# Kernel optimization log

Hardware: AMD Instinct MI355X
Metric: run time of the kernel (lower is better)

Reference implementation:

```python
import math
import jax, jax.numpy as jnp
from jax import lax
import numpy as np

D_MODEL = 1024
BATCH = 8
SEQ = 4096
DEPTH = 4
DEC_BATCH = 8
DEC_SEQ = 16
PAST_LEN = 2048

CHUNK = 64
EPS = 1e-6
N_AB = (DEPTH + 1) // 2
N_C = DEPTH // 2
DN_HEADS = 8
DN_DK = 64
DN_DV = 64
CONV_W = 4
DN_QKV = DN_HEADS * (2 * DN_DK + DN_DV)
GLA_HEADS = 8
GLA_DK = 32
GLA_DV = 64
GLA_RANK = 16
GLA_NORMALIZER = 16.0
AB_SIZES = (DN_HEADS * DN_DK, DN_HEADS * DN_DK, DN_HEADS * DN_DV,
            DN_HEADS, DN_HEADS, DN_HEADS * DN_DV,
            GLA_HEADS * GLA_DK, GLA_HEADS * GLA_DK, GLA_HEADS * GLA_DV,
            GLA_RANK, GLA_HEADS * GLA_DV)
AB_IN = sum(AB_SIZES)
AB_MIX = DN_HEADS * DN_DV + GLA_HEADS * GLA_DV
C_HEADS = 16
C_HD = 64
C_BAND_CHUNKS = 8
C_PAST = C_BAND_CHUNKS * CHUNK
C_BAND = C_PAST + CHUNK
MAX_REL = 128
D_FF = ((8 * D_MODEL // 3 + 255) // 256) * 256


def _rmsnorm(x, g):
    xf = x.astype(jnp.float32)
    y = xf * lax.rsqrt(jnp.mean(xf * xf, axis=-1, keepdims=True) + EPS)
    return (y * g.astype(jnp.float32)).astype(x.dtype)


def _l2norm(x):
    return x * lax.rsqrt(jnp.sum(x * x, axis=-1, keepdims=True) + EPS)


def _split(x, sizes):
    return jnp.split(x, [int(s) for s in np.cumsum(sizes)[:-1]], axis=-1)


def _causal_conv(x, buf, w):
    L = x.shape[1]
    xp = jnp.concatenate([buf.astype(x.dtype), x], axis=1)
    y = xp[:, 0:L] * w[0]
    for i in range(1, CONV_W):
        y = y + xp[:, i:i + L] * w[i]
    return jax.nn.silu(y), xp[:, L:]


def _chunks(x, c):
    b, l, h = x.shape[:3]
    x = x.reshape((b, l // c, c, h) + tuple(x.shape[3:]))
    return jnp.moveaxis(x, (1, 3), (0, 2))


def _unchunks(o):
    n, b, h, c, d = o.shape
    return jnp.moveaxis(o, (0, 2), (1, 3)).reshape(b, n * c, h, d)


def _gated_delta(q, k, v, g, beta, s0):
    L = q.shape[1]
    c = min(CHUNK, L)
    causal = jnp.tril(jnp.ones((c, c), dtype=bool))
    strict = jnp.tril(jnp.ones((c, c), dtype=bool), -1)
    eye = jnp.eye(c, dtype=jnp.float32)

    def step(s, inp):
        qc, kc, vc, gc, bc = inp
        gcum = jnp.cumsum(gc, axis=-1)
        decay = jnp.exp(jnp.where(causal, gcum[..., :, None] - gcum[..., None, :], -jnp.inf))
        kb = kc * bc[..., None]
        a = jnp.where(strict, jnp.einsum('bhid,bhjd->bhij', kb, kc) * decay, 0.0)
        rhs = jnp.concatenate([vc * bc[..., None], kb * jnp.exp(gcum)[..., None]], axis=-1)
        sol = lax.linalg.triangular_solve(eye + a, rhs, left_side=True, lower=True)
        dv = vc.shape[-1]
        u, wk = sol[..., :dv], sol[..., dv:]
        v_new = u - jnp.einsum('bhcd,bhde->bhce', wk, s)
        o = (jnp.einsum('bhcd,bhde->bhce', qc * jnp.exp(gcum)[..., None], s)
             + jnp.einsum('bhij,bhje->bhie', jnp.einsum('bhid,bhjd->bhij', qc, kc) * decay, v_new))
        glast = gcum[..., -1:]
        s = (s * jnp.exp(glast)[..., None]
             + jnp.einsum('bhcd,bhce->bhde', kc * jnp.exp(glast - gcum)[..., None], v_new))
        return s, o

    xs = (_chunks(q, c), _chunks(k, c), _chunks(v, c), _chunks(g, c), _chunks(beta, c))
    s, o = lax.scan(step, s0.astype(jnp.float32), xs)
    return _unchunks(o), s


def _gla(q, k, v, gk, s0):
    L = q.shape[1]
    c = min(CHUNK, L)
    causal = jnp.tril(jnp.ones((c, c), dtype=bool))

    def step(s, inp):
        qc, kc, vc, gc = inp
        b = jnp.cumsum(gc, axis=2)
        o_inter = jnp.einsum('bhcd,bhde->bhce', qc * jnp.exp(b), s)
        diff = b[:, :, :, None, :] - b[:, :, None, :, :]
        decay = jnp.exp(jnp.where(causal[:, :, None], diff, -jnp.inf))
        a = jnp.einsum('bhid,bhjd,bhijd->bhij', qc, kc, decay)
        o = o_inter + jnp.einsum('bhij,bhje->bhie', a, vc)
        blast = b[:, :, -1:, :]
        s = (s * jnp.exp(blast[:, :, 0, :])[..., None]
             + jnp.einsum('bhcd,bhce->bhde', kc * jnp.exp(blast - b), vc))
        return s, o

    xs = (_chunks(q, c), _chunks(k, c), _chunks(v, c), _chunks(gk, c))
    s, o = lax.scan(step, s0.astype(jnp.float32), xs)
    return _unchunks(o), s


def _ab_mixer(h, conv_buf, dn_s0, gla_s0, w_in, conv_w, a_log, dt_bias, dn_onorm,
              gk_w2, gk_b, gla_onorm, w_out):
    B, L, _ = h.shape
    f32 = jnp.float32
    proj = h @ w_in
    qkv_raw, dn_a, dn_b, dn_gate, gla_q, gla_k, gla_v, gla_lr, gla_gate = _split(
        proj, (DN_QKV,) + AB_SIZES[3:])
    qkv, conv_new = _causal_conv(qkv_raw, conv_buf, conv_w)
    dq, dk, dv = _split(qkv, (DN_HEADS * DN_DK, DN_HEADS * DN_DK, DN_HEADS * DN_DV))
    q = _l2norm(dq.reshape(B, L, DN_HEADS, DN_DK).astype(f32)) * (DN_DK ** -0.5)
    k = _l2norm(dk.reshape(B, L, DN_HEADS, DN_DK).astype(f32))
    v = dv.reshape(B, L, DN_HEADS, DN_DV).astype(f32)
    beta = jax.nn.sigmoid(dn_b.astype(f32))
    g = -jnp.exp(a_log.astype(f32)) * jax.nn.softplus(dn_a.astype(f32) + dt_bias.astype(f32))
    o_dn, dn_s = _gated_delta(q, k, v, g, beta, dn_s0)
    o_dn = _rmsnorm(o_dn, dn_onorm) * jax.nn.silu(dn_gate.reshape(B, L, DN_HEADS, DN_DV).astype(f32))
    q2 = gla_q.reshape(B, L, GLA_HEADS, GLA_DK).astype(f32) * (GLA_DK ** -0.5)
    k2 = gla_k.reshape(B, L, GLA_HEADS, GLA_DK).astype(f32)
    v2 = gla_v.reshape(B, L, GLA_HEADS, GLA_DV).astype(f32)
    glog = jax.nn.log_sigmoid((gla_lr @ gk_w2 + gk_b).astype(f32)) / GLA_NORMALIZER
    glog = glog.reshape(B, L, GLA_HEADS, GLA_DK)
    o_gla, gla_s = _gla(q2, k2, v2, glog, gla_s0)
    o_gla = _rmsnorm(o_gla, gla_onorm) * jax.nn.silu(gla_gate.reshape(B, L, GLA_HEADS, GLA_DV).astype(f32))
    o = jnp.concatenate([o_dn.reshape(B, L, -1), o_gla.reshape(B, L, -1)], axis=-1).astype(h.dtype)
    return o @ w_out, conv_new, dn_s, gla_s


def _rel_bias(table, rel):
    return table[:, jnp.clip(rel, -MAX_REL, MAX_REL) + MAX_REL].astype(jnp.float32)


def _band_attn_prompt(q, k, v, table):
    B, L, H, hd = q.shape
    n = L // CHUNK
    zpad = jnp.zeros((B, C_PAST, H, hd), k.dtype)
    kp = jnp.concatenate([zpad, k], axis=1)
    vp = jnp.concatenate([zpad, v], axis=1)
    qi = jnp.arange(CHUNK)
    kj = jnp.arange(C_BAND)
    bias = _rel_bias(table, qi[:, None] + C_PAST - kj[None, :])
    qc = jnp.moveaxis(q.reshape(B, n, CHUNK, H, hd), 1, 0)

    def one(args):
        c, qb = args
        kb = lax.dynamic_slice_in_dim(kp, c * CHUNK, C_BAND, axis=1)
        vb = lax.dynamic_slice_in_dim(vp, c * CHUNK, C_BAND, axis=1)
        valid = (c * CHUNK - C_PAST + kj) >= 0
        s = jnp.einsum('bqhd,bkhd->bhqk', qb, kb).astype(jnp.float32) * (hd ** -0.5) + bias
        p = jax.nn.softmax(jnp.where(valid, s, -jnp.inf), axis=-1).astype(vb.dtype)
        return jnp.einsum('bhqk,bkhd->bqhd', p, vb)

    o = lax.map(one, (jnp.arange(n), qc))
    return jnp.moveaxis(o, 0, 1).reshape(B, L, H * hd)


def _band_attn_sample(q, k, v, k_cache, v_cache, table):
    B, L, H, hd = q.shape
    nc = k_cache.shape[1]
    kk = jnp.concatenate([k_cache.astype(k.dtype), k], axis=1)
    vv = jnp.concatenate([v_cache.astype(v.dtype), v], axis=1)
    qpos = PAST_LEN + jnp.arange(L)
    kpos = jnp.concatenate([PAST_LEN - nc + jnp.arange(nc), PAST_LEN + jnp.arange(L)])
    bias = _rel_bias(table, qpos[:, None] - kpos[None, :])
    qch = qpos // CHUNK
    kch = kpos // CHUNK
    valid = (kch[None, :] <= qch[:, None]) & (kch[None, :] >= qch[:, None] - C_BAND_CHUNKS)
    s = jnp.einsum('bqhd,bkhd->bhqk', q, kk).astype(jnp.float32) * (hd ** -0.5) + bias
    p = jax.nn.softmax(jnp.where(valid, s, -jnp.inf), axis=-1).astype(vv.dtype)
    return jnp.einsum('bhqk,bkhd->bqhd', p, vv).reshape(B, L, H * hd)


def _swiglu(h, w_gu, w_down):
    gate, up = jnp.split(h @ w_gu, 2, axis=-1)
    return (jax.nn.silu(gate) * up) @ w_down


def _trunk(x, conv0, dn0, gla0, ck, cv, w, prompt):
    B, L, _ = x.shape
    convs, dns, glas, ks, vs = [], [], [], [], []
    for layer in range(DEPTH):
        i = layer // 2
        if layer % 2 == 0:
            h = _rmsnorm(x, w['ab_norm'][i])
            y, cb, sd, sg = _ab_mixer(h, conv0[i], dn0[i], gla0[i], w['ab_w_in'][i], w['dn_conv_w'][i],
                                      w['dn_a_log'][i], w['dn_dt_bias'][i], w['dn_out_norm'][i],
                                      w['gla_gk_w2'][i], w['gla_gk_b'][i], w['gla_out_norm'][i],
                                      w['ab_w_out'][i])
            convs.append(cb)
            dns.append(sd)
            glas.append(sg)
        else:
            h = _rmsnorm(x, w['c_norm'][i])
            q, k, v = jnp.split(h @ w['c_w_qkv'][i], 3, axis=-1)
            q = q.reshape(B, L, C_HEADS, C_HD)
            k = k.reshape(B, L, C_HEADS, C_HD)
            v = v.reshape(B, L, C_HEADS, C_HD)
            if prompt:
                o = _band_attn_prompt(q, k, v, w['c_rel_bias'][i])
                rows = min(C_PAST, L)
                ks.append(k[:, L - rows:])
                vs.append(v[:, L - rows:])
            else:
                o = _band_attn_sample(q, k, v, ck[i], cv[i], w['c_rel_bias'][i])
                ks.append(k)
                vs.append(v)
            y = o.astype(x.dtype) @ w['c_w_out'][i]
        x = x + y.astype(x.dtype)
        x = x + _swiglu(_rmsnorm(x, w['ffn_norm'][layer]), w['ffn_w_gu'][layer],
                        w['ffn_w_down'][layer]).astype(x.dtype)
    y_out = _rmsnorm(x, w['final_norm'])
    dt = x.dtype
    return (y_out, jnp.stack(convs).astype(dt), jnp.stack(dns).astype(dt), jnp.stack(glas).astype(dt),
            jnp.stack(ks).astype(dt), jnp.stack(vs).astype(dt))


def setup_inputs(seed: int = 0) -> dict:
    key = jax.random.key(seed)
    ks = jax.random.split(key, 32)
# ... rest of the reference not shown
```

## Files before the change

### kernel.hip

```cpp
#include <hip/hip_runtime.h>
#include <hip/hip_cooperative_groups.h>
#include <cstdio>
#include <cstdint>
namespace cg = cooperative_groups;

#ifndef MK_MULTI
#define MK_MULTI 0
#endif

#ifndef REP_MIX
#define REP_MIX 1
#endif
#ifndef REP_ATT
#define REP_ATT 1
#endif
#ifndef REP_PRO
#define REP_PRO 1
#endif
#ifndef REP_PROJ
#define REP_PROJ 1
#endif
#define LAS __attribute__((address_space(3)))
#define GAS __attribute__((address_space(1)))
typedef unsigned short bf16_t;
// ... 111 lines not shown
    f32x4 acc[2][2][4][2];
#pragma unroll
    for (int a = 0; a < 2; ++a)
#pragma unroll
        for (int b = 0; b < 2; ++b)
#pragma unroll
            for (int m = 0; m < 4; ++m)
#pragma unroll
                for (int n = 0; n < 2; ++n) acc[a][b][m][n] = (f32x4){0.f, 0.f, 0.f, 0.f};
    bf16x8 At[4][2], B0[2][2], B1[2][2];
    const char* cA = (const char*)g.A + (size_t)cur.pm * tstep; const char* cB = (const char*)g.Bt + (size_t)cur.pn * tstep;
    if constexpr (SP2) {
        PG8_STAGE(PG8_SB(0, 0), cB, voffB); PG8_STAGE(PG8_SB(0, 1), cB + hstep, voffB); PG8_STAGE(PG8_SA(0, 0), cA, voffA); PG8_STAGE(PG8_SA(0, 1), cA + hstep, voffA);
        if (wr == 1) PG8_BAR;
        PG8_WAIT_V(2); PG8_BAR;
        PG8_STAGE(PG8_SB(1, 0), cB + kstep, voffB); PG8_STAGE(PG8_SA(1, 0), cA + kstep, voffA); PG8_STAGE(PG8_SB(1, 1), cB + hstep + kstep, voffB);
        PG8_WAIT_V(6); PG8_BAR;
    } else {
        PG8_STAGE(PG8_SB(0, 0), cB, voffB); PG8_STAGE(PG8_SA(0, 0), cA, voffA); PG8_STAGE(PG8_SB(0, 1), cB + hstep, voffB); PG8_STAGE(PG8_SA(0, 1), cA + hstep, voffA);
        if (wr == 1) PG8_BAR;
        PG8_WAIT_V(4); PG8_BAR;
        PG8_STAGE(PG8_SB(1, 0), cB + kstep, voffB); PG8_STAGE(PG8_SA(1, 0), cA + kstep, voffA); PG8_STAGE(PG8_SB(1, 1), cB + hstep + kstep, voffB);
        PG8_WAIT_V(6); PG8_BAR;
    }
    for (;;) {
        const bool has_next = S.next(ui + 1, nxt);
        const char* nA = has_next ? (const char*)g.A + (size_t)nxt.pm * tstep : cA; const char* nB = has_next ? (const char*)g.Bt + (size_t)nxt.pn * tstep : cB;
        for (int t = 0; t < nt; t += 2) {
            const bool last = (t == nt - 2);
            const char* a1 = cA + (size_t)(t + 1) * kstep;
            const char* a2 = last ? nA : cA + (size_t)(t + 2) * kstep; const char* b2 = last ? nB : cB + (size_t)(t + 2) * kstep;
            const char* a3 = a2 + kstep; const char* b3 = b2 + kstep;
            if constexpr (SP2) {
            PG8_LDB(B0, 0, 0); PG8_LDB(B1, 0, 1); PG8_SCHED; PG8_LDA(At, 0, 0); PG8_STAGE(PG8_SA(1, 1), a1 + hstep, voffA);
            PG8_WAIT_V(8); PG8_WAIT_L(0); PG8_BAR; PG8_MMA(0, 0, At, B0); PG8_MMA(0, 1, At, B1); PG8_BAR; PG8_SCHED;
            PG8_LDA(At, 0, 1); PG8_STAGE(PG8_SB(0, 0), b2, voffB); PG8_STAGE(PG8_SB(0, 1), b2 + hstep, voffB); PG8_STAGE(PG8_SA(0, 0), a2, voffA);
            PG8_WAIT_V(8); PG8_WAIT_L(0); PG8_BAR; PG8_MMA(1, 0, At, B0); PG8_MMA(1, 1, At, B1); PG8_BAR; PG8_SCHED;
            PG8_LDB(B0, 1, 0); PG8_LDB(B1, 1, 1); PG8_SCHED; PG8_LDA(At, 1, 0); PG8_STAGE(PG8_SA(0, 1), a2 + hstep, voffA);
            PG8_WAIT_V(8); PG8_WAIT_L(0); PG8_BAR; PG8_MMA(0, 0, At, B0); PG8_MMA(0, 1, At, B1); PG8_BAR; PG8_SCHED;
            PG8_LDA(At, 1, 1); PG8_STAGE(PG8_SB(1, 0), b3, voffB); PG8_STAGE(PG8_SB(1, 1), b3 + hstep, voffB); PG8_STAGE(PG8_SA(1, 0), a3, voffA);
            PG8_WAIT_V(8); PG8_WAIT_L(0); PG8_BAR; PG8_MMA(1, 0, At, B0); PG8_MMA(1, 1, At, B1); PG8_BAR; PG8_SCHED;
            } else {
            PG8_LDB(B0, 0, 0); PG8_SCHED; PG8_LDA(At, 0, 0); PG8_STAGE(PG8_SA(1, 1), a1 + hstep, voffA);
            PG8_WAIT_L(8); PG8_BAR; PG8_WAIT_L(0); PG8_MMA(0, 0, At, B0); PG8_BAR; PG8_SCHED;
            PG8_LDB(B1, 0, 1); PG8_STAGE(PG8_SB(0, 0), b2, voffB);
            PG8_BAR; PG8_WAIT_L(0); PG8_MMA(0, 1, At, B1); PG8_BAR;
            PG8_LDA(At, 0, 1); PG8_STAGE(PG8_SA(0, 0), a2, voffA);
            PG8_BAR; PG8_WAIT_L(0); PG8_MMA(1, 0, At, B0); PG8_BAR; PG8_SCHED;
            PG8_STAGE(PG8_SB(0, 1), b2 + hstep, voffB);
            PG8_WAIT_V(6); PG8_BAR; PG8_MMA(1, 1, At, B1); PG8_BAR;
            PG8_LDB(B0, 1, 0); PG8_SCHED; PG8_LDA(At, 1, 0); PG8_STAGE(PG8_SA(0, 1), a2 + hstep, voffA);
            PG8_WAIT_L(8); PG8_BAR; PG8_WAIT_L(0); PG8_MMA(0, 0, At, B0); PG8_BAR; PG8_SCHED;
            PG8_LDB(B1, 1, 1); PG8_STAGE(PG8_SB(1, 0), b3, voffB);
            PG8_BAR; PG8_WAIT_L(0); PG8_MMA(0, 1, At, B1); PG8_BAR;
            PG8_LDA(At, 1, 1); PG8_STAGE(PG8_SA(1, 0), a3, voffA);
            PG8_BAR; PG8_WAIT_L(0); PG8_MMA(1, 0, At, B0); PG8_BAR; PG8_SCHED;
            PG8_STAGE(PG8_SB(1, 1), b3 + hstep, voffB);
            PG8_WAIT_V(6); PG8_BAR; PG8_MMA(1, 1, At, B1); PG8_BAR;
            }
        }
        if constexpr (ALIGN_EPI) { if (wr == 0) PG8_BAR; }
        E(acc, cur, wr, wc, fr, fq);
        if (!has_next) break;
#pragma unroll
        for (int a = 0; a < 2; ++a)
#pragma unroll
            for (int b = 0; b < 2; ++b)
#pragma unroll
                for (int m = 0; m < 4; ++m)
#pragma unroll
                    for (int n = 0; n < 2; ++n) acc[a][b][m][n] = (f32x4){0.f, 0.f, 0.f, 0.f};
        cur = nxt; cA = nA; cB = nB; ++ui;
        if constexpr (ALIGN_EPI) { if (wr == 1) PG8_BAR; }
    }
    PG8_WAIT_V(0);
    if constexpr (!ALIGN_EPI) { if (wr == 0) PG8_BAR; }
    PG8_BAR;
#undef PG8_SA
#undef PG8_SB
#undef PG8_STAGE
#undef PG8_LDA
#undef PG8_LDB
#undef PG8_MMA
#undef PG8_WAIT_V
#undef PG8_WAIT_L
#undef PG8_BAR
#undef PG8_SCHED
}
}

struct EpiArgs {
    GAS bf16_t* out; const GAS float* ssp; GAS float* gates; GAS float* o0; GAS float* o1; GAS float* o2; GAS float* o3;
    const GAS float* base_p; const GAS float* base_s; GAS float* X; GAS bf16_t* Xb; GAS float* ssp_out;
};
__device__ __forceinline__ float row_rstd(const GAS float* ssp, int row) {
    const GAS f32x4* p = (const GAS f32x4*)(ssp + (size_t)row * 16);
    const f32x4 a = p[0], b = p[1], c = p[2], d = p[3];
    const float s = ((a[0] + a[1]) + (a[2] + a[3])) + ((b[0] + b[1]) + (b[2] + b[3])) + ((c[0] + c[1]) + (c[2] + c[3])) + ((d[0] + d[1]) + (d[2] + d[3]));
    return rsqrtf(s * (1.0f / 1024.0f) + EPS);
}
template <int MODE, bool SMALL>
__device__ __forceinline__ float epi_apply(const EpiArgs& a, int row, int g32, int fq, f32x4 v0, f32x4 v1, float rstd) {
    const int c0 = 32 * g32 + 8 * fq;
    if constexpr (MODE == 0) {
        if (g32 >= ABIN / 32) return 0.f;
        v0 *= rstd; v1 *= rstd;
        u32x4 w; w.x = pk2(v0[0], v0[1]); w.y = pk2(v0[2], v0[3]); w.z = pk2(v1[0], v1[1]); w.w = pk2(v1[2], v1[3]);
        *(GAS u32x4*)(a.out + (size_t)row * ABIN + c0) = w;
        if (g32 == 48 && fq < 2) { GAS float* gp = a.gates + (size_t)row * 32 + 8 * fq; *(GAS f32x4*)gp = v0; *(GAS f32x4*)(gp + 4) = v1; }
        if (g32 == 96 && fq >= 2) { GAS float* gp = a.gates + (size_t)row * 32 + 16 + 8 * (fq - 2); *(GAS f32x4*)gp = v0; *(GAS f32x4*)(gp + 4) = v1; }
        if (c0 < DNQKV) {
            if constexpr (!SMALL) { const int t = row & (SEQ - 1), b = row >> 12; if (t >= SEQ - 3) { GAS float* d = a.o0 + (size_t)(b * 3 + (t - (SEQ - 3))) * DNQKV + c0; *(GAS f32x4*)d = v0; *(GAS f32x4*)(d + 4) = v1; } }
            else { const int r = row - TP, t = r & 15, b = r >> 4; if (t >= SSEQ - 3) { GAS float* d = a.o1 + (size_t)(b * 3 + (t - (SSEQ - 3))) * DNQKV + c0; *(GAS f32x4*)d = v0; *(GAS f32x4*)(d + 4) = v1; } }
        }
        return 0.f;
    } else if constexpr (MODE == 1) {
        v0 *= rstd; v1 *= rstd;
        u32x4 w; w.x = pk2(v0[0], v0[1]); w.y = pk2(v0[2], v0[3]); w.z = pk2(v1[0], v1[1]); w.w = pk2(v1[2], v1[3]);
        *(GAS u32x4*)(a.out + (size_t)row * NQKV + c0) = w;
        if (c0 >= 1024) {
            const int isv = c0 >= 2048, cc = c0 - 1024 - 1024 * isv;
            if constexpr (!SMALL) { const int t = row & (SEQ - 1), b = row >> 12; if (t >= SEQ - 512) { GAS float* d = a.o0 + (size_t)isv * (O_CVP - O_CKP) + (size_t)(b * 512 + (t - (SEQ - 512))) * 1024 + cc; *(GAS f32x4*)d = v0; *(GAS f32x4*)(d + 4) = v1; } }
            else { const int r = row - TP; GAS float* d = a.o2 + (size_t)isv * (O_CVS - O_CKS) + (size_t)r * 1024 + cc; *(GAS f32x4*)d = v0; *(GAS f32x4*)(d + 4) = v1; }
        }
        return 0.f;
    } else if constexpr (MODE == 2) {
        const GAS float* bp = SMALL ? a.base_s + (size_t)(row - TP) * DM + c0 : a.base_p + (size_t)row * DM + c0;
        const f32x4 x0 = *(const GAS f32x4*)bp + v0, x1 = *(const GAS f32x4*)(bp + 4) + v1;
        GAS float* xp = a.X + (size_t)row * DM + c0; *(GAS f32x4*)xp = x0; *(GAS f32x4*)(xp + 4) = x1;
        u32x4 w; w.x = pk2(x0[0], x0[1]); w.y = pk2(x0[2], x0[3]); w.z = pk2(x1[0], x1[1]); w.w = pk2(x1[2], x1[3]);
        *(GAS u32x4*)(a.Xb + (size_t)row * DM + c0) = w;
        return ((x0[0] * x0[0] + x0[1] * x0[1]) + (x0[2] * x0[2] + x0[3] * x0[3])) + ((x1[0] * x1[0] + x1[1] * x1[1]) + (x1[2] * x1[2] + x1[3] * x1[3]));
    } else {
        v0 *= rstd; v1 *= rstd;
        float h[4];
#pragma unroll
        for (int j = 0; j < 4; ++j) h[j] = silu_f(v0[j]) * v1[j];
        u32x2 w; w.x = pk2(h[0], h[1]); w.y = pk2(h[2], h[3]);
        *(GAS u32x2*)(a.out + (size_t)row * DFF + 16 * g32 + 4 * fq) = w;
        return 0.f;
    }
}
constexpr int EA_OFF = 131072 + 512;
__device__ __forceinline__ EpiArgs load_ea(const LAS unsigned long long* ap) {
    EpiArgs a;
    a.out = (GAS bf16_t*)ap[0]; a.ssp = (const GAS float*)ap[1]; a.gates = (GAS float*)ap[2]; a.o0 = (GAS float*)ap[3]; a.o1 = (GAS float*)ap[4]; a.o2 = (GAS float*)ap[5]; a.o3 = (GAS float*)ap[6];
    a.base_p = (const GAS float*)ap[7]; a.base_s = (const GAS float*)ap[8]; a.X = (GAS float*)ap[9]; a.Xb = (GAS bf16_t*)ap[10]; a.ssp_out = (GAS float*)ap[11];
    return a;
}
template <int MODE> struct Epi {
    const LAS unsigned long long* ap;
    __device__ __forceinline__ void operator()(const f32x4 (&acc)[2][2][4][2], const pg8::Unit& u, int wr, int wc, int fr, int fq) const {
        const EpiArgs a = load_ea(ap);
#pragma unroll
        for (int ai = 0; ai < 2; ++ai)
#pragma unroll
            for (int m = 0; m < 4; ++m) {
                const int row = u.pm * 256 + ai * 128 + wr * 64 + m * 16 + fr;
                float rstd = 1.f; if constexpr (MODE != 2) rstd = row_rstd(a.ssp, row);
                float ss = 0.f;
#pragma unroll
                for (int bj = 0; bj < 2; ++bj) { const int g32 = (u.pn * 256 + bj * 128 + wc * 32) >> 5; ss += epi_apply<MODE, false>(a, row, g32, fq, acc[ai][bj][m][0], acc[ai][bj][m][1], rstd); }
                if constexpr (MODE == 2) { ss += __shfl_xor(ss, 16); ss += __shfl_xor(ss, 32); if (fq == 0) a.ssp_out[(size_t)row * 16 + u.pn * 4 + wc] = ss; }
            }
    }
};

template <int MODE>
__device__ __forceinline__ void small_gemm(const bf16_t* A, const bf16_t* Bt, int Npos, int K, const LAS unsigned long long* eap, LAS unsigned char* lds, int wg, int G, int wid, int lane) {
    const int fr = lane & 15, fq = lane >> 4, ncg = (MODE == 0 ? (ABIN + 63) / 64 : Npos / 64), nunits = (TS / 16) * ncg, KW = K / 8;
    LAS f32x4* part = (LAS f32x4*)lds;
    for (int u = wg; u < nunits; u += G) {
        const int rb = u % (TS / 16), cgp = u / (TS / 16), r0 = TP + rb * 16, p0 = cgp * 64;
        f32x4 acc[4];
#pragma unroll
        for (int f = 0; f < 4; ++f) acc[f] = (f32x4){0.f, 0.f, 0.f, 0.f};
        const bf16_t* ap = A + (size_t)(r0 + fr) * K + wid * KW + 8 * fq;
        const bf16_t* bp = Bt + (size_t)(p0 + fr) * K + wid * KW + 8 * fq;
        for (int k0 = 0; k0 < KW; k0 += 32) {
            const bf16x8 av = *(const bf16x8*)(ap + k0);
            bf16x8 wv[4];
#pragma unroll
            for (int f = 0; f < 4; ++f) wv[f] = *(const bf16x8*)(bp + (size_t)(16 * f) * K + k0);
#pragma unroll
            for (int f = 0; f < 4; ++f) acc[f] = __builtin_amdgcn_mfma_f32_16x16x32_bf16(wv[f], av, acc[f], 0, 0, 0);
        }
#pragma unroll
        for (int f = 0; f < 4; ++f) part[(wid * 4 + f) * 64 + lane] = acc[f];
        __syncthreads();
        if (wid == 0) {
#pragma unroll
            for (int w = 1; w < 8; ++w)
#pragma unroll
                for (int f = 0; f < 4; ++f) acc[f] += part[(w * 4 + f) * 64 + lane];
            const int row = r0 + fr;
            const EpiArgs a = load_ea(eap);
            float rstd = 1.f; if constexpr (MODE != 2) rstd = row_rstd(a.ssp, row);
            float ss = 0.f;
#pragma unroll
            for (int gq = 0; gq < 2; ++gq) ss += epi_apply<MODE, true>(a, row, (p0 >> 5) + gq, fq, acc[2 * gq], acc[2 * gq + 1], rstd);
            if constexpr (MODE == 2) { ss += __shfl_xor(ss, 16); ss += __shfl_xor(ss, 32); if (fq == 0) a.ssp_out[(size_t)row * 16 + cgp] = ss; }
        }
        __syncthreads();
    }
}

__device__ __forceinline__ void transpose_item(const float* W, int K, int Nsrc, int gu, const float* gamma, bf16_t* WT, LAS float* scr, int item, int npb, int lane) {
    const int kb = item / npb, nb = item % npb, k0 = 64 * kb, p0 = 32 * nb;
    const int cl = p0 + pg8::perm32(lane & 31);
    int src = cl; if (gu) src = ((cl >> 2) & 1) * DFF + 4 * (cl >> 3) + (cl & 3);
    const bool valid = src < Nsrc;
#pragma unroll 8
    for (int i = 0; i < 32; ++i) { const int kk = 2 * i + (lane >> 5); float v = 0.f; if (valid) { v = W[(size_t)(k0 + kk) * Nsrc + src]; if (gamma) v *= gamma[k0 + kk]; } scr[kk * 33 + (lane & 31)] = v; }
    asm volatile("s_waitcnt lgkmcnt(0)" ::: "memory");
    const int c = lane & 7;
#pragma unroll
    for (int j = 0; j < 4; ++j) { const int n = (lane >> 3) + 8 * j; const LAS float* s = scr + (8 * c) * 33 + n;
        u32x4 o; o.x = pk2(s[0 * 33], s[1 * 33]); o.y = pk2(s[2 * 33], s[3 * 33]); o.z = pk2(s[4 * 33], s[5 * 33]); o.w = pk2(s[6 * 33], s[7 * 33]);
        *(u32x4*)(WT + (size_t)(p0 + n) * K + k0 + 8 * c) = o; }
    asm volatile("s_waitcnt lgkmcnt(0)" ::: "memory");
}
__device__ __forceinline__ void convert_matrix(const float* W, int K, int Nsrc, int Npos, int gu, const float* gamma, bf16_t* WT, LAS float* scr, int gw, int ngw, int lane) {
    const int npb = Npos / 32, nitems = (K / 64) * npb;
    for (int it = gw; it < nitems; it += ngw) transpose_item(W, K, Nsrc, gu, gamma, WT, scr, it, npb, lane);
}
__device__ __forceinline__ void convert_mats(const Params& P, LAS unsigned char* lds, int m_lo, int m_hi, int gw, int ngw, int wid, int lane) {
    LAS float* scr = (LAS float*)(lds + wid * 8704);
    unsigned char* ws = P.ws;
    for (int mi = m_lo; mi < m_hi; ++mi) {
        int type, idx;
        if (mi < 4) { type = (mi == 0) ? 0 : (mi == 1) ? 1 : (mi == 2) ? 4 : 5; idx = 0; }
        else { const int r = mi - 4, grp = r >> 2, q = r & 3;
            if (q >= 2) { type = q + 2; idx = grp + 1; } else if (grp == 1) { type = q; idx = 1; } else { type = 2 + q; idx = grp >> 1; } }
        const float* W; const float* gamma = nullptr; bf16_t* WT; int K = 1024, Nsrc, Npos, gu = 0;
        if (type == 0) { W = P.in[8] + (size_t)idx * 1024 * ABIN; gamma = P.in[7] + idx * 1024; WT = (bf16_t*)(ws + WS_WIN + idx * SZ_WIN); Nsrc = ABIN; Npos = ABPAD; }
        else if (type == 1) { W = P.in[16] + (size_t)idx * 1024 * 1024; WT = (bf16_t*)(ws + WS_WOUT + idx * SZ_W1K); Nsrc = 1024; Npos = 1024; }
        else if (type == 2) { W = P.in[18] + (size_t)idx * 1024 * NQKV; gamma = P.in[17] + idx * 1024; WT = (bf16_t*)(ws + WS_WQKV + idx * SZ_WQKV); Nsrc = NQKV; Npos = NQKV; }
        else if (type == 3) { W = P.in[20] + (size_t)idx * 1024 * 1024; WT = (bf16_t*)(ws + WS_WCOUT + idx * SZ_W1K); Nsrc = 1024; Npos = 1024; }
        else if (type == 4) { W = P.in[22] + (size_t)idx * 1024 * NGU; gamma = P.in[21] + idx * 1024; WT = (bf16_t*)(ws + WS_WGU + idx * SZ_WGU); Nsrc = NGU; Npos = NGU; gu = 1; }
        else { W = P.in[23] + (size_t)idx * DFF * 1024; WT = (bf16_t*)(ws + WS_WDN + idx * SZ_WDN); K = DFF; Nsrc = 1024; Npos = 1024; }
        convert_matrix(W, K, Nsrc, Npos, gu, gamma, WT, scr, gw, ngw, lane);
    }
}
__device__ __forceinline__ void phase_prologue(const Params& P, LAS unsigned char* lds, int gw, int ngw, int wid, int lane) {
    convert_mats(P, lds, 0, 4, gw, ngw, wid, lane);
    unsigned char* ws = P.ws;
    bf16_t* Xb = (bf16_t*)(ws + WS_XB); float* ssp = (float*)(ws + WS_SSP);
    for (int row = gw; row < TR; row += ngw) {
        const float* xr = (row < TP) ? P.in[0] + (size_t)row * DM : P.in[1] + (size_t)(row - TP) * DM;
        f32x4 v[4]; float s = 0.f;
#pragma unroll
        for (int j = 0; j < 4; ++j) { v[j] = ((const f32x4*)xr)[lane + 64 * j]; s += (v[j][0] * v[j][0] + v[j][1] * v[j][1]) + (v[j][2] * v[j][2] + v[j][3] * v[j][3]); }
        s = wave_sum(s);
#pragma unroll
        for (int j = 0; j < 4; ++j) { u32x2 w; w.x = pk2(v[j][0], v[j][1]); w.y = pk2(v[j][2], v[j][3]); ((u32x2*)(Xb + (size_t)row * DM))[lane + 64 * j] = w; }
        if (lane < 16) ssp[(size_t)row * 16 + lane] = (lane == 0) ? s : 0.f;
    }
}
__device__ __forceinline__ void phase_final(const Params& P, int gw, int ngw, int lane) {
    const GAS float* ssp = (const GAS float*)(P.ws + WS_SSP); const float* g = P.in[24];
    f32x4 gv[4];
#pragma unroll
    for (int j = 0; j < 4; ++j) gv[j] = ((const f32x4*)g)[lane + 64 * j];
    for (int row = gw; row < TR; row += ngw) {
        const float rstd = row_rstd(ssp, row);
        f32x4* xr = (f32x4*)(P.out + (size_t)row * DM);
#pragma unroll
        for (int j = 0; j < 4; ++j) { f32x4 v = xr[lane + 64 * j]; xr[lane + 64 * j] = v * rstd * gv[j]; }
    }
}

constexpr int MX_CH = 32;
#define LDS_BARRIER() asm volatile("s_waitcnt lgkmcnt(0)\n\ts_barrier" ::: "memory")
__device__ __forceinline__ void delta_unit(const Params& P, LAS unsigned char* lds, int li, bool sample, int b, int h, int half, const int tid) {
    const int lane = tid & 63, wid = __builtin_amdgcn_readfirstlane(tid >> 6);
    const int L = sample ? SSEQ : SEQ, rowbase = sample ? TP + b * SSEQ : b * SEQ;
    const bf16_t* PROJ = (const bf16_t*)(P.ws + WS_R1); const float* GATES = (const float*)(P.ws + WS_GATES); bf16_t* MIX = (bf16_t*)(P.ws + WS_MIX);
    const int NC = (L + MX_CH - 1) / MX_CH;
    constexpr int SET = 4 * 8192 + 256;
    if (wid < 4) __builtin_amdgcn_s_setprio(2);
    const int e = 32 * half + (wid & 3) * 8 + (lane >> 3), dq = lane & 7;
    f32x2 S[4];
    float* sout = P.out + (sample ? O_DNS : O_DNP) + (size_t)((li * 8 + b) * 8 + h) * 4096;
    if (wid < 4) {
        if (sample) { const float* s0 = P.in[3] + (size_t)((li * 8 + b) * 8 + h) * 4096;
#pragma unroll
            for (int j = 0; j < 4; ++j) { S[j][0] = s0[(8 * dq + 2 * j) * 64 + e]; S[j][1] = s0[(8 * dq + 2 * j + 1) * 64 + e]; } }
        else {
#pragma unroll
            for (int j = 0; j < 4; ++j) S[j] = (f32x2){0.f, 0.f}; }
    }
    const int pw = wid - 4, c = lane;
    float cwq[4], cwk[4], cwv[4], alog = 0.f, dtb = 0.f;
    float rq[11], rk[11], rv[11], ga = 0.f, gb_ = 0.f;
    if (wid >= 4) {
        const float* cw = P.in[9] + (size_t)li * 4 * DNQKV;
#pragma unroll
        for (int t = 0; t < 4; ++t) { cwq[t] = cw[t * DNQKV + h * 64 + c]; cwk[t] = cw[t * DNQKV + 512 + h * 64 + c]; cwv[t] = cw[t * DNQKV + 1024 + h * 64 + c]; }
        alog = P.in[10][li * 8 + h]; dtb = P.in[11][li * 8 + h];
    }
#define DN_LOADS(jn) do { const int t0n_ = (jn) * MX_CH + pw * 8; if ((jn) < NC && t0n_ < L) { \
        _Pragma("unroll") for (int r = 0; r < 11; ++r) { const int t = t0n_ - 3 + r, tc = max(t, 0); const bf16_t* pr = PROJ + (size_t)(rowbase + tc) * ABIN + h * 64 + c; \
            const float m = (t >= 0) ? 1.f : 0.f; rq[r] = bf2f(pr[0]) * m; rk[r] = bf2f(pr[512]) * m; rv[r] = bf2f(pr[1024]) * m; } \
        { const float* gp = GATES + (size_t)(rowbase + t0n_ + (lane & 7)) * 32; ga = gp[h]; gb_ = gp[8 + h]; } \
        if (sample && t0n_ == 0) { _Pragma("unroll") for (int r = 0; r < 3; ++r) { const float* cb = P.in[2] + (size_t)((li * 8 + b) * 3 + r) * DNQKV + h * 64 + c; rq[r] = cb[0]; rk[r] = cb[512]; rv[r] = cb[1024]; } } } } while (0)
    if (wid >= 4) DN_LOADS(0);
    for (int j = 0; j < NC + 2; ++j) {
        if (wid >= 4) {
            if (j < NC) {
                LAS float* qs = (LAS float*)(lds + (j & 1) * SET); LAS float* ks = qs + 2048; LAS float* vs = qs + 4096; LAS float* sc = qs + 8192;
                const int t0 = j * MX_CH + pw * 8;
                if (t0 < L) {
#pragma unroll
                    for (int i = 0; i < 8; ++i) {
                        float q = cwq[0] * rq[i] + cwq[1] * rq[i + 1] + cwq[2] * rq[i + 2] + cwq[3] * rq[i + 3];
                        float k = cwk[0] * rk[i] + cwk[1] * rk[i + 1] + cwk[2] * rk[i + 2] + cwk[3] * rk[i + 3];
                        float v = cwv[0] * rv[i] + cwv[1] * rv[i + 1] + cwv[2] * rv[i + 2] + cwv[3] * rv[i + 3];
                        q = silu_f(q); k = silu_f(k); v = silu_f(v);
                        const float sq = wave_sum(q * q), sk = wave_sum(k * k);
                        const int tok = pw * 8 + i;
                        qs[tok * 64 + c] = q * rsqrtf(sq + EPS) * 0.125f; ks[tok * 64 + c] = k * rsqrtf(sk + EPS); vs[tok * 64 + c] = v;
                    }
                    if (lane < 8) { const float g = -__expf(alog) * softplus_f(ga + dtb); sc[(pw * 8 + lane) * 2] = __expf(g); sc[(pw * 8 + lane) * 2 + 1] = sigmoid_f(gb_); }
                }
            }
            DN_LOADS(j + 1);
            if (j >= 2) {
                LAS float* os = (LAS float*)(lds + (j & 1) * SET) + 6144;
                const int t0 = (j - 2) * MX_CH + pw * 8;
                if (t0 < L && (c >> 5) == half) {
#pragma unroll
                    for (int i = 0; i < 8; ++i) {
                        const int tok = pw * 8 + i; const size_t row = (size_t)(rowbase + t0 + i);
                        MIX[row * DM + h * 64 + c] = (bf16_t)f2bf(os[tok * 64 + c]);
                    }
                }
            }
        } else if (j >= 1 && j <= NC) {
            LAS float* qs = (LAS float*)(lds + ((j - 1) & 1) * SET); LAS float* ks = qs + 2048; LAS float* vs = qs + 4096; LAS float* os = qs + 6144; LAS float* sc = qs + 8192;
            const int ntok = min(MX_CH, L - (j - 1) * MX_CH);
            f32x4 kA0, kA1, qA0, qA1, kB0, kB1, qB0, qB1; float vA, vB; f32x2 gA, gB;
            kA0 = *(const LAS f32x4*)(ks + 8 * dq); kA1 = *(const LAS f32x4*)(ks + 8 * dq + 4); qA0 = *(const LAS f32x4*)(qs + 8 * dq); qA1 = *(const LAS f32x4*)(qs + 8 * dq + 4);
            vA = vs[e]; gA = *(const LAS f32x2*)(sc);
#define DN_STEP(TOK, K0, K1, Q0, Q1, VE, GB, NK0, NK1, NQ0, NQ1, NVE, NGB) do { \
                const int tn_ = min((TOK) + 1, ntok - 1); \
                NK0 = *(const LAS f32x4*)(ks + tn_ * 64 + 8 * dq); NK1 = *(const LAS f32x4*)(ks + tn_ * 64 + 8 * dq + 4); NQ0 = *(const LAS f32x4*)(qs + tn_ * 64 + 8 * dq); NQ1 = *(const LAS f32x4*)(qs + tn_ * 64 + 8 * dq + 4); \
                NVE = vs[tn_ * 64 + e]; NGB = *(const LAS f32x2*)(sc + tn_ * 2); \
                const float eg = GB[0], beta = GB[1]; \
                const f32x2 wa = (f32x2){K0[0], K0[1]} * S[0] + (f32x2){K0[2], K0[3]} * S[1]; \
                const f32x2 wb = (f32x2){K1[0], K1[1]} * S[2] + (f32x2){K1[2], K1[3]} * S[3]; \
                const f32x2 ws2 = wa + wb; \
                const float w = oct_sum(ws2[0] + ws2[1]); \
                const float dl = beta * (VE - eg * w); \
                const f32x2 eg2 = (f32x2){eg, eg}, dl2 = (f32x2){dl, dl}; \
                S[0] = S[0] * eg2 + (f32x2){K0[0], K0[1]} * dl2; S[1] = S[1] * eg2 + (f32x2){K0[2], K0[3]} * dl2; \
                S[2] = S[2] * eg2 + (f32x2){K1[0], K1[1]} * dl2; S[3] = S[3] * eg2 + (f32x2){K1[2], K1[3]} * dl2; \
                const f32x2 oa = (f32x2){Q0[0], Q0[1]} * S[0] + (f32x2){Q0[2], Q0[3]} * S[1]; \
                const f32x2 ob = (f32x2){Q1[0], Q1[1]} * S[2] + (f32x2){Q1[2], Q1[3]} * S[3]; \
                const f32x2 os2 = oa + ob; \
                os[(TOK) * 64 + e] = oct_sum(os2[0] + os2[1]); } while (0)
            for (int tok = 0; tok < ntok; tok += 2) {
                DN_STEP(tok, kA0, kA1, qA0, qA1, vA, gA, kB0, kB1, qB0, qB1, vB, gB);
                DN_STEP(tok + 1, kB0, kB1, qB0, qB1, vB, gB, kA0, kA1, qA0, qA1, vA, gA);
            }
#undef DN_STEP
        }
        LDS_BARRIER();
    }
#undef DN_LOADS
    if (wid < 4) {
#pragma unroll
        for (int j = 0; j < 4; ++j) { sout[(8 * dq + 2 * j) * 64 + e] = S[j][0]; sout[(8 * dq + 2 * j + 1) * 64 + e] = S[j][1]; }
    }
    __builtin_amdgcn_s_setprio(0);
}

__device__ __forceinline__ void gla_unit(const Params& P, LAS unsigned char* lds, int li, bool sample, int b, int h, const int tid) {
    const int lane = tid & 63, wid = __builtin_amdgcn_readfirstlane(tid >> 6);
    const int L = sample ? SSEQ : SEQ, rowbase = sample ? TP + b * SSEQ : b * SEQ;
    const bf16_t* PROJ = (const bf16_t*)(P.ws + WS_R1); const float* GATES = (const float*)(P.ws + WS_GATES); bf16_t* MIX = (bf16_t*)(P.ws + WS_MIX);
    const int NC = (L + MX_CH - 1) / MX_CH;
    constexpr int SET = 3 * 4096 + 2 * 8192;
    if (wid < 4) __builtin_amdgcn_s_setprio(2);
    const int e = (wid & 3) * 16 + (lane >> 2), dq = lane & 3;
    f32x2 S[4];
    float* sout = P.out + (sample ? O_GLAS : O_GLAP) + (size_t)((li * 8 + b) * 8 + h) * 2048;
    if (wid < 4) {
        if (sample) { const float* s0 = P.in[4] + (size_t)((li * 8 + b) * 8 + h) * 2048;
#pragma unroll
            for (int j = 0; j < 4; ++j) { S[j][0] = s0[(8 * dq + 2 * j) * 64 + e]; S[j][1] = s0[(8 * dq + 2 * j + 1) * 64 + e]; } }
        else {
#pragma unroll
            for (int j = 0; j < 4; ++j) S[j] = (f32x2){0.f, 0.f}; }
    }
    const int pw = wid - 4, c = lane, c32 = lane & 31;
    float w2[16], gkb = 0.f, onorm = 0.f;
    if (wid >= 4) {
#pragma unroll
// ... 199 lines not shown
#pragma unroll
    for (int dh = 0; dh < 2; ++dh)
#pragma unroll
        for (int r4 = 0; r4 < 4; ++r4) {
            u32x2 w; w.x = pk2(o[dh][4 * r4] * rl, o[dh][4 * r4 + 1] * rl); w.y = pk2(o[dh][4 * r4 + 2] * rl, o[dh][4 * r4 + 3] * rl);
            *(u32x2*)(op + 32 * dh + 8 * r4 + 4 * hi) = w;
        }
}
__device__ __forceinline__ void attn_sample_unit(const Params& P, LAS unsigned char* lds, int li, int b, int h, const int tid) {
    const int lane = tid & 63, wid = tid >> 6;
    const bf16_t* QKV = (const bf16_t*)(P.ws + WS_R1); bf16_t* MIX = (bf16_t*)(P.ws + WS_MIX);
    LAS float* qs = (LAS float*)lds;
    LAS float* sc = qs + 1024;
    LAS float* tab = sc + 16 * 528;
    const size_t rb = (size_t)TP + b * SSEQ;
    for (int i = tid; i < 1024; i += 512) qs[i] = bf2f(QKV[(rb + (i >> 6)) * NQKV + h * 64 + (i & 63)]);
    if (tid < 257) tab[tid] = P.in[19][(size_t)(li * 16 + h) * 257 + tid];
    __syncthreads();
    const float* kc = P.in[5] + ((size_t)(li * 8 + b) * 512) * 1024 + h * 64;
    const float* vc = P.in[6] + ((size_t)(li * 8 + b) * 512) * 1024 + h * 64;
    for (int j = tid; j < 528; j += 512) {
        float kr[64];
        if (j < 512) {
#pragma unroll
            for (int d = 0; d < 16; ++d) { const f32x4 t = *(const f32x4*)(kc + (size_t)j * 1024 + 4 * d); kr[4 * d] = t[0]; kr[4 * d + 1] = t[1]; kr[4 * d + 2] = t[2]; kr[4 * d + 3] = t[3]; }
        } else {
#pragma unroll
            for (int d = 0; d < 64; ++d) kr[d] = bf2f(QKV[(rb + (j - 512)) * NQKV + 1024 + h * 64 + d]);
        }
        for (int q = 0; q < 16; ++q) {
            float s = 0.f;
#pragma unroll
            for (int d = 0; d < 64; ++d) s += qs[q * 64 + d] * kr[d];
            const int rel = (j < 512) ? (512 + q - j) : (q - (j - 512));
            sc[q * 528 + j] = s * 0.125f + tab[min(max(rel, -128), 128) + 128];
        }
    }
    __syncthreads();
    for (int q = 2 * wid; q < 2 * wid + 2; ++q) {
        float mx = -1e30f;
        for (int j = lane; j < 528; j += 64) mx = fmaxf(mx, sc[q * 528 + j]);
#pragma unroll
        for (int o = 1; o < 64; o <<= 1) mx = fmaxf(mx, __shfl_xor(mx, o));
        float sm = 0.f;
        for (int j = lane; j < 528; j += 64) { const float p = __expf(sc[q * 528 + j] - mx); sc[q * 528 + j] = p; sm += p; }
        sm = wave_sum(sm);
        const float inv = 1.0f / sm;
        for (int j = lane; j < 528; j += 64) sc[q * 528 + j] *= inv;
    }
    __syncthreads();
    {
        const int q = tid >> 5, d = 2 * (tid & 31);
        float a0 = 0.f, a1 = 0.f;
        for (int j = 0; j < 512; ++j) { const f32x2 v = *(const f32x2*)(vc + (size_t)j * 1024 + d); const float p = sc[q * 528 + j]; a0 += p * v[0]; a1 += p * v[1]; }
        for (int j = 0; j < 16; ++j) { const bf16_t* vp = QKV + (rb + j) * NQKV + 2048 + h * 64 + d; const float p = sc[q * 528 + 512 + j]; a0 += p * bf2f(vp[0]); a1 += p * bf2f(vp[1]); }
        *(unsigned*)(MIX + (rb + q) * DM + h * 64 + d) = pk2(a0, a1);
    }
    __syncthreads();
}

#define XB_TMO      128
#define XB_XCNT(j)  (256  + 64 * (j))
#define XB_XSUB(j)  (1280 + 64 * (j))
#define XB_XGEN(j)  (2304 + 64 * (j))
#define XB_TOP      3328
#define XB_TOPGEN   3392
#define XCD_BAR_WORDS 3456
#define XB_SPIN_CAP (1u << 20)
__device__ __forceinline__ unsigned xb_ld(unsigned* p)              { return __hip_atomic_load(p, __ATOMIC_RELAXED, __HIP_MEMORY_SCOPE_AGENT); }
__device__ __forceinline__ unsigned xb_add(unsigned* p, unsigned v) { return __hip_atomic_fetch_add(p, v, __ATOMIC_RELAXED, __HIP_MEMORY_SCOPE_AGENT); }
__device__ __forceinline__ unsigned xb_xcc_id() { return (unsigned)__builtin_amdgcn_s_getreg((3 << 11) | 20) & 0xFu; }
#define XB_SPIN(cond, bar) do { unsigned _sp = 0; while (cond) { __builtin_amdgcn_s_sleep(1); \
    if ((++_sp & 255u) == 0u) { if (xb_ld(&(bar)[XB_TMO])) break; if (_sp > XB_SPIN_CAP) { atomicAdd(&(bar)[XB_TMO], 1u); break; } } } } while (0)
struct XcdBarrier { unsigned* bar; unsigned x; volatile LAS unsigned* st; };
__device__ __forceinline__ XcdBarrier xcd_barrier_post(unsigned* bar, volatile LAS unsigned* st) {
    XcdBarrier b; b.bar = bar; b.x = xb_xcc_id(); b.st = st;
    if (threadIdx.x == 0) (void)xb_add(&bar[XB_XCNT(b.x)], 1u);
    return b;
}
__device__ __forceinline__ void xcd_barrier_complete(unsigned* bar, unsigned x, unsigned& nloc, unsigned& nx) {
    const unsigned G = gridDim.x * gridDim.y * gridDim.z;
    unsigned sum, cnt, mine, sp = 0u;
    for (;;) {
        sum = 0u; cnt = 0u; mine = 0u;
#pragma unroll
        for (unsigned j = 0; j < 16; ++j) { const unsigned c = xb_ld(&bar[XB_XCNT(j)]); sum += c; cnt += (c > 0u) ? 1u : 0u; mine = (j == x) ? c : mine; }
        if (sum == G) break;
        __builtin_amdgcn_s_sleep(1);
        if ((++sp & 255u) == 0u) { if (xb_ld(&bar[XB_TMO])) break; if (sp > XB_SPIN_CAP) { atomicAdd(&bar[XB_TMO], 1u); break; } }
    }
    nloc = mine > 0u ? mine : 1u; nx = cnt > 0u ? cnt : 1u;
}
__device__ __forceinline__ void xcd_barrier(const XcdBarrier& b) {
    asm volatile("s_waitcnt vmcnt(0)" ::: "memory");
    __syncthreads();
    if (threadIdx.x == 0) {
        unsigned* bar = b.bar;
        __builtin_amdgcn_s_waitcnt(0);
        unsigned nloc = b.st[0], nx = b.st[1];
        if (nloc == 0u) { xcd_barrier_complete(bar, b.x, nloc, nx); b.st[0] = nloc; b.st[1] = nx; }
        const unsigned old = xb_add(&bar[XB_XSUB(b.x)], 1u);
        const unsigned gen = old / nloc;
        if (old + 1u == (gen + 1u) * nloc) {
            __builtin_amdgcn_fence(__ATOMIC_RELEASE, "agent");
            asm volatile("s_waitcnt vmcnt(0)" ::: "memory");
            const unsigned og = xb_add(&bar[XB_TOP], 1u);
            const unsigned tg = og / nx;
            if (og + 1u == (tg + 1u) * nx) xb_add(&bar[XB_TOPGEN], 1u);
            else XB_SPIN(xb_ld(&bar[XB_TOPGEN]) == tg, bar);
            __builtin_amdgcn_fence(__ATOMIC_ACQUIRE, "agent");
            xb_add(&bar[XB_XGEN(b.x)], 1u);
            asm volatile("s_waitcnt vmcnt(0)" ::: "memory");
        } else {
            XB_SPIN(xb_ld(&bar[XB_XGEN(b.x)]) == gen, bar);
            __builtin_amdgcn_fence(__ATOMIC_ACQUIRE, "agent");
            asm volatile("s_waitcnt vmcnt(0)" ::: "memory");
        }
    }
    __syncthreads();
}

__global__ void __launch_bounds__(512, 2) hybrid_fwd(Params P) {
    extern __shared__ __attribute__((aligned(16))) unsigned char lds_raw[];
    LAS unsigned char* lds = (LAS unsigned char*)lds_raw;
    const int G = gridDim.x;
    volatile LAS unsigned* xst = (volatile LAS unsigned*)(lds + 131072 + 256);
    if (threadIdx.x < 2) xst[threadIdx.x] = 0u;
    __syncthreads();
    XcdBarrier xbar = xcd_barrier_post((unsigned*)(P.ws + WS_CTL), xst);
    int ph = P.ph_lo, rep = 0;
    while (ph < P.ph_hi) {
        int tid = threadIdx.x; asm volatile("" : "+v"(tid));
        int wg = blockIdx.x; asm volatile("" : "+s"(wg));
        const Params& Q = P;
        const int lane = tid & 63, wid = __builtin_amdgcn_readfirstlane(tid >> 6), gw = wg * 8 + wid, ngw = G * 8;
        unsigned char* ws = Q.ws;
        bf16_t* Xb = (bf16_t*)(ws + WS_XB); bf16_t* R1 = (bf16_t*)(ws + WS_R1); bf16_t* MIX = (bf16_t*)(ws + WS_MIX);
        float* GATES = (float*)(ws + WS_GATES); float* SSP = (float*)(ws + WS_SSP);
        int nrep = 1;
        if (ph == 0) nrep = REP_PRO; else if (ph != NPHASE - 1) { const int q_ = (ph - 1) % 11; if (q_ == 1) nrep = REP_MIX; else if (q_ == 7) nrep = REP_ATT; else if (q_ == 0 || q_ == 4 || q_ == 6 || q_ == 9) nrep = REP_PROJ; }
        if (ph == 0) phase_prologue(Q, lds, gw, ngw, wid, lane);
        else if (ph == NPHASE - 1) phase_final(Q, gw, ngw, lane);
        else {
            int layer, sub;
            { const int r_ = ph - 1, pair_ = r_ / 11, q_ = r_ % 11; if (q_ < 6) { layer = 2 * pair_; sub = (q_ < 2) ? q_ : (q_ == 2 ? 5 : q_ - 1); } else { layer = 2 * pair_ + 1; sub = q_ - 6; } }
            const int li = layer >> 1, odd = layer & 1;
            if (sub == 5) phase_fixup(Q, li, gw, ngw, lane);
            else if (sub == 1) {
                if (!odd) {
                    if (G == 256) {
                        if (wg < 128) delta_unit(Q, lds, li, false, wg >> 4, (wg >> 1) & 7, wg & 1, tid);
                        else if (wg < 192) { const int u = wg - 128; gla_unit(Q, lds, li, false, u >> 3, u & 7, tid); }
                        else { const int u = wg - 192; delta_unit(Q, lds, li, true, u >> 3, u & 7, 0, tid); delta_unit(Q, lds, li, true, u >> 3, u & 7, 1, tid); gla_unit(Q, lds, li, true, u >> 3, u & 7, tid);
                            if (layer == 0 && rep == 0) convert_mats(Q, lds, 4, 16, (wg - 192) * 8 + wid, 512, wid, lane); }
                    }
                } else {
                    attn_build_bias(Q, lds, li, (wg >> 1) & 15, tid);
                    for (int u = wg * 8; u < wg * 8 + 8; ++u) attn_prompt_unit(Q, lds, li, u >> 8, (u >> 4) & 15, u & 15, tid);
                    if (wg < 128) attn_sample_unit(Q, lds, li, wg >> 4, wg & 15, tid);
                }
            } else {
                pg8::Gemm g; int mode, Npos;
                g.M = TP;
                LAS unsigned long long* eap = (LAS unsigned long long*)(lds + EA_OFF);
#define EA_SET(i, p) eap[i] = (unsigned long long)(p)
                if (sub == 0) {
                    g.A = Xb; g.K = 1024;
                    if (!odd) { mode = 0; Npos = ABPAD; g.Bt = (const bf16_t*)(ws + WS_WIN + li * SZ_WIN);
                        if (tid == 0) { EA_SET(0, R1); EA_SET(1, SSP); EA_SET(2, GATES); EA_SET(3, Q.out + O_CONVP + (size_t)li * 8 * 3 * DNQKV); EA_SET(4, Q.out + O_CONVS + (size_t)li * 8 * 3 * DNQKV); } }
                    else { mode = 1; Npos = NQKV; g.Bt = (const bf16_t*)(ws + WS_WQKV + li * SZ_WQKV);
                        if (tid == 0) { EA_SET(0, R1); EA_SET(1, SSP); EA_SET(3, Q.out + O_CKP + (size_t)li * 8 * 512 * 1024); EA_SET(4, Q.out + O_CVP + (size_t)li * 8 * 512 * 1024); EA_SET(5, Q.out + O_CKS + (size_t)li * 8 * 16 * 1024); EA_SET(6, Q.out + O_CVS + (size_t)li * 8 * 16 * 1024); } }
                } else if (sub == 2) {
                    mode = 2; Npos = 1024; g.A = MIX; g.K = 1024; g.Bt = (const bf16_t*)(ws + (odd ? WS_WCOUT : WS_WOUT) + li * SZ_W1K);
                    if (tid == 0) { EA_SET(7, (layer == 0) ? Q.in[0] : Q.out); EA_SET(8, (layer == 0) ? Q.in[1] : Q.out + (size_t)TP * DM); EA_SET(9, Q.out); EA_SET(10, Xb); EA_SET(11, SSP); }
                } else if (sub == 3) {
                    mode = 3; Npos = NGU; g.A = Xb; g.K = 1024; g.Bt = (const bf16_t*)(ws + WS_WGU + layer * SZ_WGU);
                    if (tid == 0) { EA_SET(0, R1); EA_SET(1, SSP); }
                } else {
                    mode = 2; Npos = 1024; g.A = R1; g.K = DFF; g.Bt = (const bf16_t*)(ws + WS_WDN + layer * SZ_WDN);
                    if (tid == 0) { EA_SET(7, Q.out); EA_SET(8, Q.out + (size_t)TP * DM); EA_SET(9, Q.out); EA_SET(10, Xb); EA_SET(11, SSP); }
                }
#undef EA_SET
                g.N = Npos;
                __syncthreads();
                pg8::StaticOrder S; S.init(TP, Npos, G, wg);
                if (mode == 0) { small_gemm<0>(g.A, g.Bt, Npos, g.K, eap, lds, wg, G, wid, lane); Epi<0> E{eap}; pg8::gemm_phase<Epi<0>, true, true>(lds, g, S, E, tid); }
                else if (mode == 1) { small_gemm<1>(g.A, g.Bt, Npos, g.K, eap, lds, wg, G, wid, lane); Epi<1> E{eap}; pg8::gemm_phase<Epi<1>, true, true>(lds, g, S, E, tid); }
                else if (mode == 2) { small_gemm<2>(g.A, g.Bt, Npos, g.K, eap, lds, wg, G, wid, lane); Epi<2> E{eap}; pg8::gemm_phase<Epi<2>, true, true>(lds, g, S, E, tid); }
                else { small_gemm<3>(g.A, g.Bt, Npos, g.K, eap, lds, wg, G, wid, lane); Epi<3> E{eap}; pg8::gemm_phase<Epi<3>, true, true>(lds, g, S, E, tid); }
            }
        }
        if (++rep >= nrep) { rep = 0; ++ph; }
        if (ph < P.ph_hi) { if (ph == 1 && rep == 0) cg::this_grid().sync(); else xcd_barrier(xbar); }
    }
}

extern "C" void kernel_launch(void* const* d_in, const int* in_sizes, int n_in, void* d_out, int out_size, void* d_ws, size_t ws_size, hipStream_t stream) {
    static int grid = 0;
    if (grid == 0) {
        if (n_in != 25 || (size_t)out_size != O_END || ws_size < WS_END) { fprintf(stderr, "kernel_launch: unexpected sizes n_in %d out %d ws %zu (need %zu)\n", n_in, out_size, ws_size, (size_t)WS_END); grid = -1; return; }
        if (hipFuncSetAttribute((const void*)hybrid_fwd, hipFuncAttributeMaxDynamicSharedMemorySize, LDS_BYTES) != hipSuccess) { fprintf(stderr, "kernel_launch: hipFuncSetAttribute failed\n"); grid = -1; return; }
        int dev = 0, cus = 0, per_cu = 0;
        hipGetDevice(&dev); hipDeviceGetAttribute(&cus, hipDeviceAttributeMultiprocessorCount, dev);
        hipOccupancyMaxActiveBlocksPerMultiprocessor(&per_cu, (const void*)hybrid_fwd, 512, LDS_BYTES);
        (void)hipGetLastError();
        if (cus != 256 || per_cu < 1) fprintf(stderr, "kernel_launch: note: cus %d per_cu %d\n", cus, per_cu);
        grid = 256;
    }
    if (grid < 0) return;
    Params p{};
    for (int i = 0; i < 25; ++i) p.in[i] = (const float*)d_in[i];
    p.out = (float*)d_out; p.ws = (unsigned char*)d_ws;
#if MK_MULTI
    for (int ph = 0; ph < NPHASE; ++ph) { p.ph_lo = ph; p.ph_hi = ph + 1; hipLaunchKernelGGL(hybrid_fwd, dim3(grid), dim3(512), LDS_BYTES, stream, p); }
#else
    (void)hipMemsetAsync((char*)d_ws + WS_CTL, 0, CTL_BYTES, stream);
    p.ph_lo = 0; p.ph_hi = NPHASE;
    void* args[] = {&p};
    hipError_t e = hipLaunchCooperativeKernel((const void*)hybrid_fwd, dim3(grid), dim3(512), args, LDS_BYTES, stream);
    if (e != hipSuccess) fprintf(stderr, "cooperative launch failed: %s\n", hipGetErrorString(e));
#endif
}
```

Baseline: 5.933 ms.

## Batch epilogue loads, hoist weight transpose loads, defer more weight conversion

The GEMM epilogue now loads all row sum-of-squares partials up front and computes each row's rstd with shuffles. For the residual mode it batches base loads before writing X, Xb and the new partials. The weight transpose loads all 32 values into registers before scaling and storing to LDS, using a mask instead of a branch. The prologue converts only the first matrix, and the other three move into the layer-0 mixer phase run by the spare decode workgroups. This aims to overlap conversion with the recurrent phase and raise memory-level parallelism, at the cost of more registers and a heavier tail for those workgroups.

```diff
diff --git a/kernel.hip b/kernel.hip
--- a/kernel.hip
+++ b/kernel.hip
@@ -287,17 +287,48 @@
     const LAS unsigned long long* ap;
     __device__ __forceinline__ void operator()(const f32x4 (&acc)[2][2][4][2], const pg8::Unit& u, int wr, int wc, int fr, int fq) const {
         const EpiArgs a = load_ea(ap);
-#pragma unroll
-        for (int ai = 0; ai < 2; ++ai)
-#pragma unroll
-            for (int m = 0; m < 4; ++m) {
-                const int row = u.pm * 256 + ai * 128 + wr * 64 + m * 16 + fr;
-                float rstd = 1.f; if constexpr (MODE != 2) rstd = row_rstd(a.ssp, row);
-                float ss = 0.f;
-#pragma unroll
-                for (int bj = 0; bj < 2; ++bj) { const int g32 = (u.pn * 256 + bj * 128 + wc * 32) >> 5; ss += epi_apply<MODE, false>(a, row, g32, fq, acc[ai][bj][m][0], acc[ai][bj][m][1], rstd); }
-                if constexpr (MODE == 2) { ss += __shfl_xor(ss, 16); ss += __shfl_xor(ss, 32); if (fq == 0) a.ssp_out[(size_t)row * 16 + u.pn * 4 + wc] = ss; }
+        if constexpr (MODE != 2) {
+            f32x4 pq[2][4]; float rs[2][4];
+#pragma unroll
+            for (int ai = 0; ai < 2; ++ai)
+#pragma unroll
+                for (int m = 0; m < 4; ++m) { const int row = u.pm * 256 + ai * 128 + wr * 64 + m * 16 + fr; pq[ai][m] = *(const GAS f32x4*)(a.ssp + (size_t)row * 16 + 4 * fq); }
+#pragma unroll
+            for (int ai = 0; ai < 2; ++ai)
+#pragma unroll
+                for (int m = 0; m < 4; ++m) { float sp = (pq[ai][m][0] + pq[ai][m][1]) + (pq[ai][m][2] + pq[ai][m][3]); sp += __shfl_xor(sp, 16); sp += __shfl_xor(sp, 32); rs[ai][m] = rsqrtf(sp * (1.0f / 1024.0f) + EPS); }
+#pragma unroll
+            for (int ai = 0; ai < 2; ++ai)
+#pragma unroll
+                for (int m = 0; m < 4; ++m) {
+                    const int row = u.pm * 256 + ai * 128 + wr * 64 + m * 16 + fr;
+#pragma unroll
+                    for (int bj = 0; bj < 2; ++bj) { const int g32 = (u.pn * 256 + bj * 128 + wc * 32) >> 5; (void)epi_apply<MODE, false>(a, row, g32, fq, acc[ai][bj][m][0], acc[ai][bj][m][1], rs[ai][m]); }
+                }
+        } else {
+#pragma unroll
+            for (int g2 = 0; g2 < 4; ++g2) {
+                const int ai = g2 >> 1, m0 = (g2 & 1) * 2;
+                f32x4 bs[2][2][2];
+#pragma unroll
+                for (int mm = 0; mm < 2; ++mm)
+#pragma unroll
+                    for (int bj = 0; bj < 2; ++bj) { const int row = u.pm * 256 + ai * 128 + wr * 64 + (m0 + mm) * 16 + fr, c0 = u.pn * 256 + bj * 128 + wc * 32 + 8 * fq;
+                        const GAS float* bp = a.base_p + (size_t)row * DM + c0; bs[mm][bj][0] = *(const GAS f32x4*)bp; bs[mm][bj][1] = *(const GAS f32x4*)(bp + 4); }
+#pragma unroll
+                for (int mm = 0; mm < 2; ++mm) {
+                    const int m = m0 + mm, row = u.pm * 256 + ai * 128 + wr * 64 + m * 16 + fr; float ss = 0.f;
+#pragma unroll
+                    for (int bj = 0; bj < 2; ++bj) { const int c0 = u.pn * 256 + bj * 128 + wc * 32 + 8 * fq;
+                        const f32x4 x0 = bs[mm][bj][0] + acc[ai][bj][m][0], x1 = bs[mm][bj][1] + acc[ai][bj][m][1];
+                        GAS float* xp = a.X + (size_t)row * DM + c0; *(GAS f32x4*)xp = x0; *(GAS f32x4*)(xp + 4) = x1;
+                        u32x4 w; w.x = pk2(x0[0], x0[1]); w.y = pk2(x0[2], x0[3]); w.z = pk2(x1[0], x1[1]); w.w = pk2(x1[2], x1[3]);
+                        *(GAS u32x4*)(a.Xb + (size_t)row * DM + c0) = w;
+                        ss += ((x0[0] * x0[0] + x0[1] * x0[1]) + (x0[2] * x0[2] + x0[3] * x0[3])) + ((x1[0] * x1[0] + x1[1] * x1[1]) + (x1[2] * x1[2] + x1[3] * x1[3])); }
+                    ss += __shfl_xor(ss, 16); ss += __shfl_xor(ss, 32); if (fq == 0) a.ssp_out[(size_t)row * 16 + u.pn * 4 + wc] = ss;
+                }
             }
+        }
     }
 };
 
@@ -345,8 +376,16 @@
     const int cl = p0 + pg8::perm32(lane & 31);
     int src = cl; if (gu) src = ((cl >> 2) & 1) * DFF + 4 * (cl >> 3) + (cl & 3);
     const bool valid = src < Nsrc;
-#pragma unroll 8
-    for (int i = 0; i < 32; ++i) { const int kk = 2 * i + (lane >> 5); float v = 0.f; if (valid) { v = W[(size_t)(k0 + kk) * Nsrc + src]; if (gamma) v *= gamma[k0 + kk]; } scr[kk * 33 + (lane & 31)] = v; }
+    const int srcc = valid ? src : 0; const float vmask = valid ? 1.f : 0.f;
+    float wv[32];
+#pragma unroll
+    for (int i = 0; i < 32; ++i) wv[i] = W[(size_t)(k0 + 2 * i + (lane >> 5)) * Nsrc + srcc];
+    if (gamma) {
+#pragma unroll
+        for (int i = 0; i < 32; ++i) wv[i] *= gamma[k0 + 2 * i + (lane >> 5)];
+    }
+#pragma unroll
+    for (int i = 0; i < 32; ++i) scr[(2 * i + (lane >> 5)) * 33 + (lane & 31)] = wv[i] * vmask;
     asm volatile("s_waitcnt lgkmcnt(0)" ::: "memory");
     const int c = lane & 7;
 #pragma unroll
@@ -378,7 +417,7 @@
     }
 }
 __device__ __forceinline__ void phase_prologue(const Params& P, LAS unsigned char* lds, int gw, int ngw, int wid, int lane) {
-    convert_mats(P, lds, 0, 4, gw, ngw, wid, lane);
+    convert_mats(P, lds, 0, 1, gw, ngw, wid, lane);
     unsigned char* ws = P.ws;
     bf16_t* Xb = (bf16_t*)(ws + WS_XB); float* ssp = (float*)(ws + WS_SSP);
     for (int row = gw; row < TR; row += ngw) {
@@ -884,7 +923,7 @@
                         if (wg < 128) delta_unit(Q, lds, li, false, wg >> 4, (wg >> 1) & 7, wg & 1, tid);
                         else if (wg < 192) { const int u = wg - 128; gla_unit(Q, lds, li, false, u >> 3, u & 7, tid); }
                         else { const int u = wg - 192; delta_unit(Q, lds, li, true, u >> 3, u & 7, 0, tid); delta_unit(Q, lds, li, true, u >> 3, u & 7, 1, tid); gla_unit(Q, lds, li, true, u >> 3, u & 7, tid);
-                            if (layer == 0 && rep == 0) convert_mats(Q, lds, 4, 16, (wg - 192) * 8 + wid, 512, wid, lane); }
+                            if (layer == 0 && rep == 0) convert_mats(Q, lds, 1, 16, (wg - 192) * 8 + wid, 512, wid, lane); }
                     }
                 } else {
                     attn_build_bias(Q, lds, li, (wg >> 1) & 15, tid);
```

New measurement: 5.708 ms. 3.8% less time.
